# Kernel optimization log

Hardware: AMD Instinct MI355X
Metric: run time of the kernel (lower is better)

The kernel has to match this reference:

```python
import math
import jax
import jax.numpy as jnp
from jax import lax
import numpy as np

D_MODEL = 1024
BATCH = 16
SEQ = 2048
DEPTH = 2

CTX_LEN = 256
GRID_W = 64
N_BRANCHES = 4
BRANCH_WIDTH = 512
POOL_WIDTH = 512
POOL_GROUP = 128
POOL_WINDOWS = (2, 4, 8, 16)
SSD_HEADS = 8
SSD_HEADDIM = 64
SSD_INNER = SSD_HEADS * SSD_HEADDIM
SSD_GROUPS = 2
SSD_STATE = 64
SSD_XBC = SSD_INNER + 2 * SSD_GROUPS * SSD_STATE
SSD_CONV = 5
SSD_CHUNK = 128
DIFF_HEADS = 4
DIFF_DK = 64
DIFF_DV = 2 * DIFF_DK
DIFF_QK_WIDTH = DIFF_HEADS * 2 * DIFF_DK
DIFF_V_WIDTH = DIFF_HEADS * DIFF_DV
ATTN_BLOCK = 128
ROPE_BASE = 10000.0
SGU_WIDTH = 512
SGU_GROUPS = 4
SGU_GROUP_W = SGU_WIDTH // SGU_GROUPS
SGU_CHUNK = 128
N_EXPERTS = 16
EXPERT_FF = 512
EC_CAPACITY_FACTOR = 2
LN_EPS = 1e-5
ALPHA = (2 * DEPTH) ** 0.25
BETA = (8 * DEPTH) ** -0.25
PROJ_WIDTHS = (POOL_WIDTH, SSD_INNER, SSD_XBC, 2 * SSD_HEADS, DIFF_QK_WIDTH, DIFF_QK_WIDTH, DIFF_V_WIDTH, 2 * SGU_WIDTH)
IN_COLS = sum(PROJ_WIDTHS)


def layer_norm(x, g, b):
    xf = x.astype(jnp.float32)
    mu = jnp.mean(xf, axis=-1, keepdims=True)
    var = jnp.mean(jnp.square(xf - mu), axis=-1, keepdims=True)
    return ((xf - mu) * lax.rsqrt(var + LN_EPS) * g + b).astype(x.dtype)


def rms_norm(xf, g):
    return xf * lax.rsqrt(jnp.mean(jnp.square(xf), axis=-1, keepdims=True) + LN_EPS) * g


def modulate(x, shift, scale):
    return x * (1 + scale) + shift


def flip(t):
    return jnp.flip(t, axis=1)


def pool_mix(xp, pool_w, pool_scale):
    bsz, n, _ = xp.shape
    xf = xp.astype(jnp.float32)
    cs = jnp.concatenate([jnp.zeros((bsz, 1, POOL_WIDTH), jnp.float32), jnp.cumsum(xf, axis=1)], axis=1)
    t = jnp.arange(n)
    outs = []
    for g, w in enumerate(POOL_WINDOWS):
        lo = jnp.clip(t - w // 2, 0, n)
        hi = jnp.clip(t + w // 2, 0, n)
        csg = cs[:, :, g * POOL_GROUP:(g + 1) * POOL_GROUP]
        mean = (csg[:, hi] - csg[:, lo]) / (hi - lo).astype(jnp.float32)[None, :, None]
        outs.append(mean - xf[:, :, g * POOL_GROUP:(g + 1) * POOL_GROUP])
    pooled = jnp.stack(outs, axis=2).astype(xp.dtype)
    mixed = jnp.einsum('bngc,gcd->bngd', pooled, pool_w).reshape(bsz, n, POOL_WIDTH)
    return mixed * pool_scale


def depthwise_conv(x, w, b):
    ch = x.shape[-1]
    y = lax.conv_general_dilated(x, w[:, None, :].astype(x.dtype), window_strides=(1,),
                                 padding=[(SSD_CONV // 2, SSD_CONV // 2)],
                                 dimension_numbers=('NWC', 'WIO', 'NWC'), feature_group_count=ch)
    return y + b


def ssd_prep(xbc, dt_raw, conv_w, conv_b, dt_bias):
    bsz, n, _ = xbc.shape
    xbc = jax.nn.silu(depthwise_conv(xbc, conv_w, conv_b))
    xs, bm, cm = jnp.split(xbc, [SSD_INNER, SSD_INNER + SSD_GROUPS * SSD_STATE], axis=-1)
    dt = jax.nn.softplus(dt_raw.astype(jnp.float32).reshape(bsz, n, 2, SSD_HEADS) + dt_bias.astype(jnp.float32))
    return (xs.reshape(bsz, n, SSD_HEADS, SSD_HEADDIM),
            bm.reshape(bsz, n, SSD_GROUPS, SSD_STATE),
            cm.reshape(bsz, n, SSD_GROUPS, SSD_STATE),
            dt[:, :, 0], dt[:, :, 1])


def ssd_chunked(x, dt, a_neg, bmat, cmat, init_state, with_output):
    f32 = jnp.float32
    bsz, n, nh, hp = x.shape
    nc = n // SSD_CHUNK
    rep = nh // SSD_GROUPS
    xdt = (x.astype(f32) * dt[..., None]).reshape(bsz, nc, SSD_CHUNK, nh, hp)
    a_cs = jnp.cumsum((dt * a_neg).reshape(bsz, nc, SSD_CHUNK, nh).transpose(0, 3, 1, 2), axis=-1)
    bh = jnp.repeat(bmat.astype(f32), rep, axis=2).reshape(bsz, nc, SSD_CHUNK, nh, SSD_STATE)
    ch = jnp.repeat(cmat.astype(f32), rep, axis=2).reshape(bsz, nc, SSD_CHUNK, nh, SSD_STATE)
    decay_to_end = jnp.exp(a_cs[..., -1:] - a_cs)
    chunk_states = jnp.einsum('bclhn,bhcl,bclhp->bchpn', bh, decay_to_end, xdt)
    chunk_decay = jnp.exp(a_cs[..., -1])

    def carry_step(state, inp):
        s_k, d_k = inp
        return state * d_k[:, :, None, None] + s_k, state

    final, entering = lax.scan(carry_step, init_state,
                               (jnp.moveaxis(chunk_states, 1, 0), jnp.moveaxis(chunk_decay, 2, 0)))
    if not with_output:
        return None, final
    entering = jnp.moveaxis(entering, 0, 1)
    seg = a_cs[..., :, None] - a_cs[..., None, :]
    lower = jnp.tril(jnp.ones((SSD_CHUNK, SSD_CHUNK), dtype=bool))
    lmat = jnp.exp(jnp.where(lower, seg, -jnp.inf))
    scores = jnp.einsum('bclhn,bcshn->bhcls', ch, bh) * lmat
    y = (jnp.einsum('bhcls,bcshp->bclhp', scores, xdt)
         + jnp.einsum('bclhn,bchpn,bhcl->bclhp', ch, entering, jnp.exp(a_cs)))
    return y.reshape(bsz, n, nh, hp), final


def ssd_finish(y_f, y_b, xs, z, d_skip, g):
    bsz, n = z.shape[:2]
    y = y_f + y_b + d_skip.astype(jnp.float32)[:, None] * xs.astype(jnp.float32)
    y = y.reshape(bsz, n, SSD_INNER) * jax.nn.silu(z.astype(jnp.float32))
    return rms_norm(y, g.astype(jnp.float32)).astype(z.dtype)


def rotate(x, pos):
    half = x.shape[-1] // 2
    inv = ROPE_BASE ** (-jnp.arange(half, dtype=jnp.float32) / half)
    ang = pos.astype(jnp.float32)[:, None] * inv
    cos = jnp.cos(ang)[None, :, None, :]
    sin = jnp.sin(ang)[None, :, None, :]
    xf = x.astype(jnp.float32)
    x1, x2 = xf[..., :half], xf[..., half:]
    return jnp.concatenate([x1 * cos - x2 * sin, x1 * sin + x2 * cos], axis=-1).astype(x.dtype)


def axial_rope(x, rows, cols):
    half = x.shape[-1] // 2
    return jnp.concatenate([rotate(x[..., :half], rows), rotate(x[..., half:], cols)], axis=-1)


def diff_heads(q, rows, cols, use_rope):
    bsz, n, _ = q.shape
    q = q.reshape(bsz, n, DIFF_HEADS * 2, DIFF_DK)
    if use_rope:
        q = axial_rope(q, rows, cols)
    q = q.reshape(bsz, n, DIFF_HEADS, 2, DIFF_DK).transpose(0, 2, 3, 1, 4)
    return q[:, :, 0], q[:, :, 1]


def value_heads(v):
    bsz, n, _ = v.shape
    return v.reshape(bsz, n, DIFF_HEADS, DIFF_DV).transpose(0, 2, 1, 3)


def diff_attend(q1, q2, k1, k2, v, lam):
    scale = DIFF_DK ** -0.5
    s1 = jnp.einsum('bhqd,bhkd->bhqk', q1, k1).astype(jnp.float32) * scale
    s2 = jnp.einsum('bhqd,bhkd->bhqk', q2, k2).astype(jnp.float32) * scale
    a = jax.nn.softmax(s1, axis=-1) - lam * jax.nn.softmax(s2, axis=-1)
    return jnp.einsum('bhqk,bhkd->bhqd', a.astype(v.dtype), v)


def blocked_diff_attention(q1, q2, k1, k2, v, lam):
    bsz, nh, n, dk = q1.shape
    nb = n // ATTN_BLOCK

    def blocks(q):
        return q.reshape(bsz, nh, nb, ATTN_BLOCK, dk).transpose(2, 0, 1, 3, 4)

    out = lax.map(lambda qq: diff_attend(qq[0], qq[1], k1, k2, v, lam), (blocks(q1), blocks(q2)))
    return out.transpose(1, 2, 0, 3, 4).reshape(bsz, nh, n, DIFF_DV)


def diff_head_norm(o, g, lam_init):
    bsz, nh, n, dv = o.shape
    of = rms_norm(o.astype(jnp.float32), g.astype(jnp.float32)) * (1.0 - lam_init)
    return of.transpose(0, 2, 1, 3).reshape(bsz, n, nh * dv).astype(o.dtype)


def spatial_gating(uv, ln_g, ln_b, w_s, b_s):
    bsz, n, _ = uv.shape
    u, v = jnp.split(jax.nn.gelu(uv), 2, axis=-1)
    v = layer_norm(v, ln_g, ln_b)
    vg = v.reshape(bsz, n // SGU_CHUNK, SGU_CHUNK, SGU_GROUPS, SGU_GROUP_W)
    vm = jnp.einsum('gpq,bcqgd->bcpgd', w_s, vg) + b_s.T[None, None, :, :, None]
    return u * vm.reshape(bsz, n, SGU_WIDTH)


def merge_branches(h, branches, w_gate, w_branch, w_out):
    acc = jax.nn.sigmoid(h @ w_gate[0]) * (branches[0] @ w_branch[0])
    for k in range(1, N_BRANCHES):
        acc = acc + jax.nn.sigmoid(h @ w_gate[k]) * (branches[k] @ w_branch[k])
    return acc @ w_out


def token_mixer(h_lat, h_ctx, rows, cols, layer_idx, need_ctx, w_in, conv_w, conv_b, a_log, dt_bias,
                ssd_d, ssd_norm_g, diff_lambda, diff_norm_g, pool_w, pool_scale, sgu_ln_g, sgu_ln_b,
                sgu_w, sgu_b, w_gate, w_branch, w_out):
    offsets = np.cumsum(PROJ_WIDTHS)[:-1].tolist()
    pool_l, z_l, xbc_l, dt_l, q_l, k_l, v_l, uv_l = jnp.split(h_lat @ w_in, offsets, axis=-1)
    pool_c, z_c, xbc_c, dt_c, q_c, k_c, v_c, uv_c = jnp.split(h_ctx @ w_in, offsets, axis=-1)

    y_pool_l = pool_mix(pool_l, pool_w, pool_scale)

    a_neg = -jnp.exp(a_log.astype(jnp.float32))
    xs_c, bm_c, cm_c, dtf_c, dtb_c = ssd_prep(xbc_c, dt_c, conv_w, conv_b, dt_bias)
    zero = jnp.zeros((h_ctx.shape[0], SSD_HEADS, SSD_HEADDIM, SSD_STATE), jnp.float32)
    yf_c, sf_c = ssd_chunked(xs_c, dtf_c, a_neg[0], bm_c, cm_c, zero, need_ctx)
    yb_c, sb_c = ssd_chunked(flip(xs_c), flip(dtb_c), a_neg[1], flip(bm_c), flip(cm_c), zero, need_ctx)
    xs_l, bm_l, cm_l, dtf_l, dtb_l = ssd_prep(xbc_l, dt_l, conv_w, conv_b, dt_bias)
    yf_l, _ = ssd_chunked(xs_l, dtf_l, a_neg[0], bm_l, cm_l, sf_c, True)
    yb_l, _ = ssd_chunked(flip(xs_l), flip(dtb_l), a_neg[1], flip(bm_l), flip(cm_l), sb_c, True)
    y_ssd_l = ssd_finish(yf_l, flip(yb_l), xs_l, z_l, ssd_d, ssd_norm_g)

    lam_init = 0.8 - 0.6 * math.exp(-0.3 * layer_idx)
    dl = diff_lambda.astype(jnp.float32)
    lam = jnp.exp(jnp.sum(dl[0] * dl[1])) - jnp.exp(jnp.sum(dl[2] * dl[3])) + lam_init
    q1_l, q2_l = diff_heads(q_l, rows, cols, True)
    k1_l, k2_l = diff_heads(k_l, rows, cols, True)
    k1_c, k2_c = diff_heads(k_c, rows, cols, False)
    vh_l, vh_c = value_heads(v_l), value_heads(v_c)
    k1_all = jnp.concatenate([k1_l, k1_c], axis=2)
    k2_all = jnp.concatenate([k2_l, k2_c], axis=2)
    v_all = jnp.concatenate([vh_l, vh_c], axis=2)
    y_diff_l = diff_head_norm(blocked_diff_attention(q1_l, q2_l, k1_all, k2_all, v_all, lam), diff_norm_g, lam_init)

    y_sgu_l = spatial_gating(uv_l, sgu_ln_g, sgu_ln_b, sgu_w, sgu_b)

    y_lat = merge_branches(h_lat, (y_pool_l, y_ssd_l, y_diff_l, y_sgu_l), w_gate, w_branch, w_out)
# ... rest of the reference not shown
```

## Files before the change

kernel.hip:

```cpp
#include <hip/hip_runtime.h>
#include <hip/hip_cooperative_groups.h>
#include <cstdio>
#include <cstdint>
namespace cg = cooperative_groups;

typedef unsigned short u16;
using bf16x8 = __attribute__((ext_vector_type(8))) short;
using bf16x4 = __attribute__((ext_vector_type(4))) short;
using f32x4 = __attribute__((ext_vector_type(4))) float;
using u32x4 = __attribute__((ext_vector_type(4))) unsigned;

#define DI __device__ __forceinline__
#define MFMA16(a, b, c) __builtin_amdgcn_mfma_f32_16x16x32_bf16((a), (b), (c), 0, 0, 0)

constexpr int NB = 16, SEQ = 2048, CTXL = 256, SP = 2304, NTOK = NB * SP, DM = 1024;
constexpr int HROWS = 8 * SP;
constexpr int INC = 4368, INP = 4480;
constexpr int NFFN_LAT = 65536, NFFN_ALL = 73728;
constexpr float LN_EPS = 1e-5f;
constexpr float ALPHA = 1.41421356237309515f;
constexpr int SMEM_BYTES = 81920;
constexpr int NPHASE = 2 + 2 * (2 * 5 + 7);


constexpr size_t al256(size_t x) { return (x + 255) & ~(size_t)255; }
constexpr size_t U_ = (size_t)NTOK * 512 * 2;
constexpr size_t OFF_WinT = 0;
constexpr size_t OFF_WgT = OFF_WinT + al256((size_t)2 * INP * 1024 * 2);
constexpr size_t OFF_WbT = OFF_WgT + al256((size_t)2 * 4 * 1024 * 1024 * 2);
constexpr size_t OFF_WoT = OFF_WbT + al256((size_t)2 * 4 * 1024 * 512 * 2);
constexpr size_t OFF_poolT = OFF_WoT + al256((size_t)2 * 1024 * 1024 * 2);
constexpr size_t OFF_sguW = OFF_poolT + al256((size_t)2 * 4 * 128 * 128 * 2);
constexpr size_t OFF_mod = OFF_sguW + al256((size_t)2 * 4 * 128 * 128 * 2);
constexpr size_t OFF_rope = OFF_mod + al256((size_t)2 * 17 * 6144 * 4);
constexpr size_t OFF_lamv = OFF_rope + al256(64 * 16 * 2 * 4);
constexpr size_t OFF_bar = OFF_lamv + 256;
constexpr size_t OFF_aff = OFF_bar + 32768;
constexpr size_t OFF_rank = OFF_aff + al256((size_t)NTOK * 16 * 4);
constexpr size_t OFF_ssq = OFF_rank + al256((size_t)NTOK * 16 * 4);
constexpr size_t OFF_tokidx = OFF_ssq + al256((size_t)NTOK * 8 * 4);
constexpr size_t OFF_gatev = OFF_tokidx + al256((size_t)NFFN_ALL * 4);
constexpr size_t OFF_dtbuf = OFF_gatev + al256((size_t)NFFN_ALL * 4);
constexpr size_t OFF_decay = OFF_dtbuf + al256((size_t)HROWS * 16 * 4);
constexpr size_t OFF_H = OFF_decay + al256((size_t)8 * 2 * 8 * 18 * 4);
constexpr size_t OFF_Y = OFF_H + 2 * U_;
constexpr size_t OFF_xsT = OFF_Y;
constexpr size_t OFF_cstate = OFF_Y + U_ / 2;
constexpr size_t OFF_enter = OFF_Y + U_;
constexpr size_t OFF_bm = OFF_Y + U_ + U_ / 2;
constexpr size_t OFF_cm = OFF_bm + U_ / 8;
constexpr size_t OFF_bmT = OFF_cm + U_ / 8;
constexpr size_t OFF_RM = OFF_Y + 2 * U_;
constexpr size_t OFF_xp = OFF_RM;
constexpr size_t OFF_z = OFF_xp + U_ / 2;
constexpr size_t OFF_xbc = OFF_z + U_ / 2;
constexpr size_t OFF_o1 = OFF_xbc;
constexpr size_t OFF_q = OFF_xbc + (U_ / 4) * 3;
constexpr size_t OFF_k = OFF_q + U_ / 2;
constexpr size_t OFF_vT = OFF_k + U_ / 2;
constexpr size_t OFF_gvT = OFF_vT + U_ / 2;
constexpr size_t OFF_br0 = OFF_gvT + U_ / 2;
constexpr size_t OFF_br1 = OFF_br0 + U_;
constexpr size_t OFF_br2 = OFF_br1 + U_;
constexpr size_t OFF_br3 = OFF_br2 + U_;
constexpr size_t OFF_acc = OFF_RM;
constexpr size_t OFF_W13T = OFF_RM;
constexpr size_t OFF_W2T = OFF_W13T + (size_t)16 * 1024 * 1024 * 2;
constexpr size_t OFF_hid = OFF_W2T + (size_t)16 * 1024 * 512 * 2;
constexpr size_t OFF_ye = OFF_hid + (size_t)NFFN_ALL * 512 * 2;
constexpr size_t WS_MIX_END = OFF_br3 + U_;
constexpr size_t WS_FFN_END = OFF_ye + (size_t)NFFN_ALL * 1024 * 2;
constexpr size_t WS_NEED = WS_MIX_END > WS_FFN_END ? WS_MIX_END : WS_FFN_END;

struct Params {
  const float *x, *c, *ctx, *c_ctx, *w_mod, *b_mod, *w_in, *conv_w, *conv_b, *a_log, *dt_bias, *ssd_d, *ssd_norm_g,
      *diff_lambda, *diff_norm_g, *pool_w, *pool_scale, *sgu_ln_g, *sgu_ln_b, *sgu_w, *sgu_b, *w_gate, *w_branch, *w_out,
      *ln1_g, *ln1_b, *w_router, *w1, *w3, *w2, *ln2_g, *ln2_b;
  float* out;
  char* ws;
};

DI int TID() { int t = (int)__builtin_amdgcn_workitem_id_x(); asm volatile("" : "+v"(t)); return t; }
typedef __bf16 bf2_t __attribute__((ext_vector_type(2)));
typedef float f2_t __attribute__((ext_vector_type(2)));
typedef unsigned u32x2 __attribute__((ext_vector_type(2)));
DI unsigned pack2(float a, float b) { f2_t v = {a, b}; return __builtin_bit_cast(unsigned, __builtin_convertvector(v, bf2_t)); }
DI u16 f2bf(float x) { return (u16)(pack2(x, 0.f) & 0xffffu); }
DI float bf2f(u16 v) { return __uint_as_float(((unsigned)v) << 16); }
DI float bflo(unsigned p) { return __uint_as_float(p << 16); }
DI float bfhi(unsigned p) { return __uint_as_float(p & 0xffff0000u); }
DI float sigmoidf_(float x) { return __builtin_amdgcn_rcpf(1.f + __expf(-x)); }
DI float siluf_(float x) { return x * __builtin_amdgcn_rcpf(1.f + __expf(-x)); }
DI float geluf_(float x) { float y = 0.7978845608028654f * (x + 0.044715f * x * x * x); float t = 1.f - 2.f * __builtin_amdgcn_rcpf(__expf(2.f * y) + 1.f); return 0.5f * x * (1.f + t); }
DI float softplusf_(float x) { return x > 20.f ? x : log1pf(__expf(x)); }
DI bf16x4 pack4(float a, float b, float c, float d) { u32x2 r = {pack2(a, b), pack2(c, d)}; return __builtin_bit_cast(bf16x4, r); }
DI bf16x4 pack4v(f32x4 v) { return pack4(v[0], v[1], v[2], v[3]); }
DI float wave_sum(float v) { for (int o = 32; o > 0; o >>= 1) v += __shfl_xor(v, o); return v; }

template <int MI, int NI, bool SWAP, bool LOWREG = false>
DI void mma_lds(const u16* As, int lda, const u16* Bs, int ldb, int ksteps, f32x4 (&acc)[MI][NI], int fr, int fq) {
  for (int ks = 0; ks < ksteps; ++ks) {
    if (LOWREG) __builtin_amdgcn_sched_barrier(0);
    bf16x8 a[MI], b[NI];
#pragma unroll
    for (int m = 0; m < MI; ++m) a[m] = *(const bf16x8*)(As + (m * 16 + fr) * lda + ks * 32 + fq * 8);
#pragma unroll
    for (int n = 0; n < NI; ++n) b[n] = *(const bf16x8*)(Bs + (n * 16 + fr) * ldb + ks * 32 + fq * 8);
#pragma unroll
    for (int m = 0; m < MI; ++m)
#pragma unroll
      for (int n = 0; n < NI; ++n) acc[m][n] = SWAP ? MFMA16(b[n], a[m], acc[m][n]) : MFMA16(a[m], b[n], acc[m][n]);
  }
}

constexpr int LDT = 72;
template <int NI, bool SWAP, bool GATHER, bool PF2 = true>
DI void gemm_main(const u16* __restrict__ A, int lda, const int* __restrict__ aidx, int arow0, const u16* __restrict__ Bt, int ldb, int brow0,
                  int K, f32x4 (&acc)[4][NI], u16* smem) {
  constexpr int BN = NI * 32;
  constexpr int NBL = BN / 32;
  const int tid = TID(), wave = tid >> 6, lane = tid & 63, fr = lane & 15, fq = lane >> 4;
  const int wr = wave >> 1, wc = wave & 1;
  u16* As = smem;
  u16* Bs = smem + 2 * 128 * LDT;
  const int lr = tid >> 3, lc = (tid & 7) * 8;
  const u16* ap[4];
#pragma unroll
  for (int i = 0; i < 4; ++i) {
    int r = arow0 + lr + 32 * i;
    size_t rr = GATHER ? (size_t)aidx[r] : (size_t)r;
    ap[i] = A + rr * lda + lc;
  }
  const u16* bp = Bt + (size_t)(brow0 + lr) * ldb + lc;
  u32x4 ra0[4], rb0[NBL], ra1[4], rb1[NBL];
  const int nk = K / 64;
#define GLOAD(RA, RB, KO)                                                                   \
  {                                                                                         \
    _Pragma("unroll") for (int i = 0; i < 4; ++i) RA[i] = *(const u32x4*)(ap[i] + (KO));    \
    _Pragma("unroll") for (int i = 0; i < NBL; ++i) RB[i] = *(const u32x4*)(bp + (size_t)(32 * i) * ldb + (KO)); \
  }
#define SSTORE_A(RA, BUF) { _Pragma("unroll") for (int i = 0; i < 4; ++i) *(u32x4*)(As + (BUF) * 128 * LDT + (lr + 32 * i) * LDT + lc) = RA[i]; }
#define SSTORE_B(RB, BUF) { _Pragma("unroll") for (int i = 0; i < NBL; ++i) *(u32x4*)(Bs + (BUF) * BN * LDT + (lr + 32 * i) * LDT + lc) = RB[i]; }
#define SSTORE(RA, RB, BUF) { SSTORE_A(RA, BUF) SSTORE_B(RB, BUF) }
#define COMPUTE(BUF) mma_lds<4, NI, SWAP, !PF2>(As + (BUF) * 128 * LDT + wr * 64 * LDT, LDT, Bs + (BUF) * BN * LDT + wc * (NI * 16) * LDT, LDT, 2, acc, fr, fq)
#define COMPUTE_KS(BUF, KS) mma_lds<4, NI, SWAP, false>(As + (BUF) * 128 * LDT + wr * 64 * LDT + (KS) * 32, LDT, Bs + (BUF) * BN * LDT + wc * (NI * 16) * LDT + (KS) * 32, LDT, 1, acc, fr, fq)
  if (PF2) {
    GLOAD(ra0, rb0, 0);
    GLOAD(ra1, rb1, 64);
    __syncthreads();
    SSTORE(ra0, rb0, 0);
    __syncthreads();
    for (int kt = 0; kt < nk; kt += 2) {
      __builtin_amdgcn_iglp_opt(0);
      if (kt + 2 < nk) GLOAD(ra0, rb0, (kt + 2) * 64);
      COMPUTE_KS(0, 0);
      SSTORE_A(ra1, 1);
      COMPUTE_KS(0, 1);
      SSTORE_B(rb1, 1);
      __syncthreads();
      if (kt + 3 < nk) GLOAD(ra1, rb1, (kt + 3) * 64);
      COMPUTE_KS(1, 0);
      if (kt + 2 < nk) SSTORE_A(ra0, 0);
      COMPUTE_KS(1, 1);
      if (kt + 2 < nk) SSTORE_B(rb0, 0);
      __syncthreads();
    }
  } else {
    GLOAD(ra0, rb0, 0);
    __syncthreads();
    SSTORE(ra0, rb0, 0);
    __syncthreads();
    for (int kt = 0; kt < nk; kt += 2) {
      GLOAD(ra0, rb0, (kt + 1) * 64);
      COMPUTE(0);
      SSTORE(ra0, rb0, 1);
// ... 920 lines not shown
  for (;;) {
    const int it = wq_next(wq_ctr(P, ph), smem);
    if (it >= 144 * 12) break;
    ssd_prep_item(P, l, hb, it / 12, it % 12, smem);
  }
}

DI void ssd_state_item(const Params& P, int l, int hb, int item, char* smem) {
  const int tid = TID(), wave = tid >> 6, lane = tid & 63, fr = lane & 15, fq = lane >> 4;
  const int h = item & 7, jp = (item >> 3) % 18, bl = (item >> 3) / 18;
  const int mt = bl * 18 + jp;
  const int hrow0 = bl * SP + jp * 128;
  u16* At = (u16*)smem;
  u16* Bt = At + 64 * LDK;
  float* dts = (float*)(Bt + 64 * LDK);
  float* S = dts + 128;
  float* wgt = S + 128;
  __syncthreads();
  u32x4 xr[4];
  {
    const u16* bsrc = ((u16*)(P.ws + OFF_bmT)) + ((size_t)mt * 128 + (h >> 2) * 64) * 128;
    const u16* xsrc = ((u16*)(P.ws + OFF_xsT)) + ((size_t)mt * 512 + h * 64) * 128;
#pragma unroll
    for (int i = 0; i < 4; ++i) {
      int cid = tid + 256 * i; int r = cid >> 4, c8 = (cid & 15) * 8;
      *(u32x4*)(Bt + r * LDK + c8) = *(const u32x4*)(bsrc + (size_t)r * 128 + c8);
      xr[i] = *(const u32x4*)(xsrc + (size_t)r * 128 + c8);
    }
  }
  const int wr = wave >> 1, wc = wave & 1;
#pragma unroll 1
  for (int dir = 0; dir < 2; ++dir) {
    ssd_scalars(P, l, hrow0, h, dir, dts, S, wgt);
    const float total = (dir == 0) ? S[127] : S[0];
    __syncthreads();
    if (tid < 128) wgt[tid] = dts[tid] * __expf(total - S[tid]);
    __syncthreads();
#pragma unroll
    for (int i = 0; i < 4; ++i) {
      int cid = tid + 256 * i; int r = cid >> 4, c8 = (cid & 15) * 8;
      u32x4 o;
#pragma unroll
      for (int e2 = 0; e2 < 4; ++e2) o[e2] = pack2(bflo(xr[i][e2]) * wgt[c8 + 2 * e2], bfhi(xr[i][e2]) * wgt[c8 + 2 * e2 + 1]);
      *(u32x4*)(At + r * LDK + c8) = o;
    }
    __syncthreads();
    f32x4 acc[2][2];
#pragma unroll
    for (int m = 0; m < 2; ++m) { acc[m][0] = f32x4{0.f, 0.f, 0.f, 0.f}; acc[m][1] = f32x4{0.f, 0.f, 0.f, 0.f}; }
    mma_lds<2, 2, true>(At + wr * 32 * LDK, LDK, Bt + wc * 32 * LDK, LDK, 4, acc, fr, fq);
    u16* cs = ((u16*)(P.ws + OFF_cstate)) + (((size_t)(bl * 2 + dir) * 8 + h) * 18 + jp) * 4096;
#pragma unroll
    for (int m = 0; m < 2; ++m)
#pragma unroll
      for (int nn = 0; nn < 2; ++nn) *(bf16x4*)(cs + (wr * 32 + m * 16 + fr) * 64 + wc * 32 + nn * 16 + fq * 4) = pack4v(acc[m][nn]);
    if (tid == 0) ((float*)(P.ws + OFF_decay))[((bl * 2 + dir) * 8 + h) * 18 + jp] = __expf(total);
  }
}

DI void phase_carry(const Params& P) {
  const int total = 8 * 2 * 8 * 4096;
  for (int idx = blockIdx.x * 256 + TID(); idx < total; idx += gridDim.x * 256) {
    int pn = idx & 4095, bdh = idx >> 12;
    int dir = (bdh >> 3) & 1;
    const u16* __restrict__ cs = ((const u16*)(P.ws + OFF_cstate)) + (size_t)bdh * SSD_STATE_STRIDE + pn;
    u16* __restrict__ en = ((u16*)(P.ws + OFF_enter)) + (size_t)bdh * SSD_STATE_STRIDE + pn;
    const float* __restrict__ dc = ((const float*)(P.ws + OFF_decay)) + bdh * 18;
    float cv[18], dv[18];
#pragma unroll
    for (int jp = 0; jp < 18; ++jp) { cv[jp] = bf2f(cs[(size_t)jp * 4096]); dv[jp] = dc[jp]; }
    float state = 0.f;
    if (dir == 0) {
#pragma unroll
      for (int st = 0; st < 18; ++st) {
        const int jp = st < 2 ? 16 + st : st - 2;
        en[(size_t)jp * 4096] = f2bf(state);
        state = state * dv[jp] + cv[jp];
      }
    } else {
#pragma unroll
      for (int st = 0; st < 18; ++st) {
        const int jp = 17 - st;
        en[(size_t)jp * 4096] = f2bf(state);
        state = state * dv[jp] + cv[jp];
      }
    }
  }
}

DI void ssd_out_item(const Params& P, int l, int hb, int item, char* smem) {
  const int tid = TID(), wave = tid >> 6, lane = tid & 63, fr = lane & 15, fq = lane >> 4;
  const int h = item & 7, jp = (item >> 3) % 18, bl = (item >> 3) / 18;
  const bool lat = jp < 16;
  const int n = lat ? SEQ : CTXL;
  const int p0 = lat ? jp * 128 : (jp - 16) * 128;
  const int seqbase = bl * SP + (lat ? 0 : SEQ);
  const int hrow0 = bl * SP + jp * 128;
  u16* Cs = (u16*)smem;
  u16* xT = Cs + 128 * LDT;
  u16* Et = xT + 64 * LDK;
  u16* Un = Et + 64 * LDT;
  float* fs = (float*)(Un + 128 * LDK);
  float* dts = fs;
  float* S = fs + 128;
  float* tmp = fs + 256;
  const int grp = h >> 2;
  __syncthreads();
  {
    const int mt = bl * 18 + jp;
    const u16* csrc = ((u16*)(P.ws + OFF_cm)) + (size_t)hrow0 * 128 + grp * 64;
    const u16* bsrc = ((u16*)(P.ws + OFF_bm)) + (size_t)hrow0 * 128 + grp * 64;
    const u16* xsrc = ((u16*)(P.ws + OFF_xsT)) + ((size_t)mt * 512 + h * 64) * 128;
#pragma unroll
    for (int i = 0; i < 4; ++i) {
      int cid = tid + 256 * i;
      int r = cid >> 3, c8 = (cid & 7) * 8;
      *(u32x4*)(Cs + r * LDT + c8) = *(const u32x4*)(csrc + (size_t)r * 128 + c8);
      *(u32x4*)(Un + r * LDT + c8) = *(const u32x4*)(bsrc + (size_t)r * 128 + c8);
      int r2 = cid >> 4, c82 = (cid & 15) * 8;
      *(u32x4*)(xT + r2 * LDK + c82) = *(const u32x4*)(xsrc + (size_t)r2 * 128 + c82);
    }
  }
  __syncthreads();
  f32x4 cb[2][8];
#pragma unroll
  for (int m = 0; m < 2; ++m)
#pragma unroll
    for (int nn = 0; nn < 8; ++nn) cb[m][nn] = f32x4{0.f, 0.f, 0.f, 0.f};
  mma_lds<2, 8, false>(Cs + wave * 32 * LDT, LDT, Un, LDT, 2, cb, fr, fq);
  f32x4 yacc[2][4];
#pragma unroll
  for (int m = 0; m < 2; ++m)
#pragma unroll
    for (int nn = 0; nn < 4; ++nn) yacc[m][nn] = f32x4{0.f, 0.f, 0.f, 0.f};
#pragma unroll 1
  for (int dir = 0; dir < 2; ++dir) {
    __syncthreads();
    ssd_scalars(P, l, hrow0, h, dir, dts, S, tmp);
#pragma unroll
    for (int m = 0; m < 2; ++m)
#pragma unroll
      for (int j = 0; j < 4; ++j) {
        int lrow = wave * 32 + m * 16 + fq * 4 + j;
        float Sl = S[lrow];
#pragma unroll
        for (int nn = 0; nn < 8; ++nn) {
          int s = nn * 16 + fr;
          bool ok = dir == 0 ? (s <= lrow) : (s >= lrow);
          float coef = ok ? __expf(Sl - S[s]) * dts[s] : 0.f;
          Un[lrow * LDK + s] = f2bf(cb[m][nn][j] * coef);
        }
      }
    {
      const u16* en = ((u16*)(P.ws + OFF_enter)) + (((size_t)(bl * 2 + dir) * 8 + h) * 18 + jp) * 4096;
      for (int cid = tid; cid < 512; cid += 256) {
        int pr = cid >> 3, c8 = (cid & 7) * 8;
        *(u32x4*)(Et + pr * LDT + c8) = *(const u32x4*)(en + pr * 64 + c8);
      }
    }
    __syncthreads();
    mma_lds<2, 4, true>(Un + wave * 32 * LDK, LDK, xT, LDK, 4, yacc, fr, fq);
    f32x4 yi[2][4];
#pragma unroll
    for (int m = 0; m < 2; ++m)
#pragma unroll
      for (int nn = 0; nn < 4; ++nn) yi[m][nn] = f32x4{0.f, 0.f, 0.f, 0.f};
    mma_lds<2, 4, true>(Cs + wave * 32 * LDT, LDT, Et, LDT, 2, yi, fr, fq);
#pragma unroll
    for (int m = 0; m < 2; ++m) {
      float e = __expf(S[wave * 32 + m * 16 + fr]);
#pragma unroll
      for (int nn = 0; nn < 4; ++nn)
#pragma unroll
        for (int j = 0; j < 4; ++j) yacc[m][nn][j] += e * yi[m][nn][j];
    }
  }
  const float dsk = P.ssd_d[l * 8 + h];
  const float* gn = P.ssd_norm_g + l * 512 + h * 64;
#pragma unroll
  for (int m = 0; m < 2; ++m) {
    int lrow = wave * 32 + m * 16 + fr;
    float ss = 0.f;
#pragma unroll
    for (int nn = 0; nn < 4; ++nn) {
      int pc = nn * 16 + fq * 4;
      bf16x4 zz = *(const bf16x4*)(((u16*)(P.ws + OFF_z)) + (size_t)(hrow0 + lrow) * 512 + h * 64 + pc);
      float4 g4 = *(const float4*)(gn + pc);
      float gg[4] = {g4.x, g4.y, g4.z, g4.w};
      float o[4];
#pragma unroll
      for (int j = 0; j < 4; ++j) {
        float y = yacc[m][nn][j] + dsk * bf2f(xT[(pc + j) * LDK + lrow]);
        y *= siluf_(bf2f((u16)zz[j]));
        ss += y * y;
        o[j] = y * gg[j];
      }
      *(bf16x4*)(((u16*)(P.ws + OFF_br1)) + ((size_t)hb * HROWS + hrow0 + lrow) * 512 + h * 64 + pc) = pack4(o[0], o[1], o[2], o[3]);
    }
    ss += __shfl_xor(ss, 16);
    ss += __shfl_xor(ss, 32);
    if (fq == 0) ((float*)(P.ws + OFF_ssq))[((size_t)hb * HROWS + hrow0 + lrow) * 8 + h] = ss;
  }
}


DI void merge_tile(const Params& P, int l, int mt, int nt, char* smem) {
  const int row0 = mt * 128;
#pragma unroll 1
  for (int kq = 0; kq < 4; ++kq) {
    unsigned gp[4][4][2];
    {
      f32x4 g[4][4];
      zero_acc<4>(g);
      gemm_main<4, true, false, true>(((u16*)(P.ws + OFF_H)), DM, nullptr, row0, ((u16*)(P.ws + OFF_WgT)) + ((size_t)l * 4 + kq) * 1024 * 1024, 1024, nt * 128, 1024, g, (u16*)smem);
#pragma unroll
      for (int m = 0; m < 4; ++m)
#pragma unroll
        for (int n = 0; n < 4; ++n) {
          gp[m][n][0] = pack2(sigmoidf_(g[m][n][0]), sigmoidf_(g[m][n][1]));
          gp[m][n][1] = pack2(sigmoidf_(g[m][n][2]), sigmoidf_(g[m][n][3]));
        }
    }
    f32x4 bb[4][4];
    zero_acc<4>(bb);
    const u16* br = ((u16*)(P.ws + OFF_br0)) + (size_t)kq * (U_ / 2);
    gemm_main<4, true, false, false>(br, 512, nullptr, row0, ((u16*)(P.ws + OFF_WbT)) + ((size_t)l * 4 + kq) * 1024 * 512, 512, nt * 128, 512, bb, (u16*)smem);
    const int tid = TID(), wave = tid >> 6, lane = tid & 63, fr = lane & 15, fq = lane >> 4;
    const int wr = wave >> 1, wc = wave & 1;
#pragma unroll
    for (int m = 0; m < 4; ++m) {
      const int r = row0 + wr * 64 + m * 16 + fr;
      float rs = 1.f;
      if (kq == 1) {
        const float* sq = ((float*)(P.ws + OFF_ssq)) + (size_t)r * 8;
        float4 a = *(const float4*)sq, b = *(const float4*)(sq + 4);
        rs = rsqrtf((a.x + a.y + a.z + a.w + b.x + b.y + b.z + b.w) * (1.f / 512.f) + LN_EPS);
      }
#pragma unroll
      for (int n = 0; n < 4; ++n) {
        u32x2* dst = (u32x2*)(((u16*)(P.ws + OFF_acc)) + (size_t)r * DM + nt * 128 + wc * 64 + n * 16 + fq * 4);
        u32x2 prev = {0u, 0u};
        if (kq > 0) prev = *dst;
        const unsigned g0 = gp[m][n][0], g1 = gp[m][n][1];
        u32x2 o;
        o[0] = pack2(bflo(prev[0]) + bflo(g0) * bb[m][n][0] * rs, bfhi(prev[0]) + bfhi(g0) * bb[m][n][1] * rs);
        o[1] = pack2(bflo(prev[1]) + bflo(g1) * bb[m][n][2] * rs, bfhi(prev[1]) + bfhi(g1) * bb[m][n][3] * rs);
        *dst = o;
      }
    }
  }
}

DI void phase_merge(const Params& P, int l, char* smem, int ph) {
  const bool last = (l == 1);
  for (;;) {
    const int it = wq_next(wq_ctr(P, ph), smem);
    if (it >= 288 * 8) break;
    int mt = it / 8, nt = it % 8;
    if (last && (mt % 18) >= 16) continue;
    merge_tile(P, l, mt, nt, smem);
  }
}

DI void phase_outproj(const Params& P, int l, char* smem, int ph) {
  const bool last = (l == 1);
  const int tid = TID(), wave = tid >> 6, lane = tid & 63, fr = lane & 15, fq = lane >> 4;
  const int wr = wave >> 1, wc = wave & 1;
  for (;;) {
    const int it = wq_next(wq_ctr(P, ph), smem);
    if (it >= 288 * 8) break;
    int mt = it / 8, nt = it % 8;
    if (last && (mt % 18) >= 16) continue;
    f32x4 acc[4][4];
    zero_acc<4>(acc);
    gemm_main<4, true, false>(((u16*)(P.ws + OFF_acc)), DM, nullptr, mt * 128, ((u16*)(P.ws + OFF_WoT)) + (size_t)l * 1024 * 1024, 1024, nt * 128, 1024, acc, (u16*)smem);
#pragma unroll
    for (int m = 0; m < 4; ++m)
#pragma unroll
      for (int n = 0; n < 4; ++n) {
        int r = mt * 128 + wr * 64 + m * 16 + fr, c = nt * 128 + wc * 64 + n * 16 + fq * 4;
        *(bf16x4*)(((u16*)(P.ws + OFF_Y)) + (size_t)r * DM + c) = pack4v(acc[m][n]);
      }
  }
}

DI void phase_ffn1(const Params& P, int l, char* smem, int ph) {
  const bool last = (l == 1);
  const int tid = TID(), wave = tid >> 6, lane = tid & 63, fr = lane & 15, fq = lane >> 4;
  const int wr = wave >> 1, wc = wave & 1;
  const int nmt = last ? 512 : 576;
  for (;;) {
    const int it = wq_next(wq_ctr(P, ph), smem);
    if (it >= nmt * 8) break;
    int mt = it / 8, nt = it % 8;
    int R0 = mt * 128;
    int e = R0 < NFFN_LAT ? (R0 >> 8) & 15 : (R0 - NFFN_LAT) >> 9;
    f32x4 acc[4][4];
    zero_acc<4>(acc);
    gemm_main<4, true, true>(((u16*)(P.ws + OFF_H)), DM, ((int*)(P.ws + OFF_tokidx)), R0, ((u16*)(P.ws + OFF_W13T)) + (size_t)e * 1024 * 1024, 1024, nt * 128, 1024, acc, (u16*)smem);
#pragma unroll
    for (int m = 0; m < 4; ++m)
#pragma unroll
      for (int n2 = 0; n2 < 2; ++n2) {
        int r = R0 + wr * 64 + m * 16 + fr;
        int hc = (nt * 4 + wc * 2 + n2) * 16 + fq * 4;
        f32x4 a = acc[m][2 * n2], b = acc[m][2 * n2 + 1];
        *(bf16x4*)(((u16*)(P.ws + OFF_hid)) + (size_t)r * 512 + hc) = pack4(siluf_(a[0]) * b[0], siluf_(a[1]) * b[1], siluf_(a[2]) * b[2], siluf_(a[3]) * b[3]);
      }
  }
}
// ... 11 lines not shown
    int e = R0 < NFFN_LAT ? (R0 >> 8) & 15 : (R0 - NFFN_LAT) >> 9;
    f32x4 acc[4][4];
    zero_acc<4>(acc);
    gemm_main<4, true, false>(((u16*)(P.ws + OFF_hid)), 512, nullptr, R0, ((u16*)(P.ws + OFF_W2T)) + (size_t)e * 1024 * 512, 512, nt * 128, 512, acc, (u16*)smem);
#pragma unroll
    for (int m = 0; m < 4; ++m) {
      int r = R0 + wr * 64 + m * 16 + fr;
      float gt = ((float*)(P.ws + OFF_gatev))[r];
#pragma unroll
      for (int n = 0; n < 4; ++n) {
        int c = nt * 128 + wc * 64 + n * 16 + fq * 4;
        f32x4 v = acc[m][n];
        *(bf16x4*)(((u16*)(P.ws + OFF_ye)) + (size_t)r * DM + c) = pack4(v[0] * gt, v[1] * gt, v[2] * gt, v[3] * gt);
      }
    }
  }
}

DI void phase_mix2(const Params& P, int l, int hb, char* smem, int ph) {
  const bool last = (l == 1);
  const int nG = 576, nA = 576, nS = 1152, nP = 576;
  for (;;) {
    const int it = wq_next(wq_ctr(P, ph), smem);
    if (it >= nA + nG + nS + nP) break;
    if (it < nG) {
      const int mt = it >> 2, g = it & 3;
      if (last && (mt % 18) >= 16) continue;
      sgu_item(P, l, hb, mt, g, smem);
    } else if (it < nG + nA) {
      const int ia = it - nG;
      if (last && ia >= 512) continue;
      attn_item(P, l, hb, ia, smem);
    } else if (it < nA + nG + nS) {
      ssd_state_item(P, l, hb, it - nA - nG, smem);
    } else {
      const int t = it - nA - nG - nS;
      const int mt = t >> 2, g = t & 3;
      if (last && (mt % 18) >= 16) continue;
      pool_item(P, l, hb, mt, g, smem);
    }
  }
}

DI void phase_ssd_out(const Params& P, int l, int hb, char* smem, int ph) {
  const bool last = (l == 1);
  for (;;) {
    const int it = wq_next(wq_ctr(P, ph), smem);
    if (it >= 8 * 18 * 8) break;
    int jp = (it >> 3) % 18;
    if (last && jp >= 16) continue;
    ssd_out_item(P, l, hb, it, smem);
  }
}

#define XB_TMO      128
#define XB_XCNT(j)  (256  + 64 * (j))
#define XB_XSUB(j)  (1280 + 64 * (j))
#define XB_XGEN(j)  (2304 + 64 * (j))
#define XB_TOP      3328
#define XB_TOPGEN   3392
#define XCD_BAR_WORDS 3456
#define XB_SPIN_CAP (1u << 18)
#define LAS __attribute__((address_space(3)))

__device__ __forceinline__ unsigned xb_ld(unsigned* p)              { return __hip_atomic_load(p, __ATOMIC_RELAXED, __HIP_MEMORY_SCOPE_AGENT); }
__device__ __forceinline__ unsigned xb_add(unsigned* p, unsigned v) { return __hip_atomic_fetch_add(p, v, __ATOMIC_RELAXED, __HIP_MEMORY_SCOPE_AGENT); }
__device__ __forceinline__ unsigned xb_xcc_id() { return (unsigned)__builtin_amdgcn_s_getreg((3 << 11) | 20) & 0xFu; }
#define XB_SPIN(cond, bar) do { unsigned _sp = 0; while (cond) { __builtin_amdgcn_s_sleep(1); \
    if ((++_sp & 255u) == 0u) { if (xb_ld(&(bar)[XB_TMO])) break; if (_sp > XB_SPIN_CAP) { atomicAdd(&(bar)[XB_TMO], 1u); break; } } } } while (0)

struct XcdBarrier {
    unsigned* bar; unsigned x;
    volatile LAS unsigned* st;
};

__device__ __forceinline__ XcdBarrier xcd_barrier_post(unsigned* bar, volatile LAS unsigned* st) {
    XcdBarrier b; b.bar = bar; b.x = xb_xcc_id(); b.st = st;
    if (threadIdx.x == 0) (void)xb_add(&bar[XB_XCNT(b.x)], 1u);
    return b;
}
__device__ __forceinline__ void xcd_barrier_complete(unsigned* bar, unsigned x, unsigned& nloc, unsigned& nx) {
    const unsigned G = gridDim.x * gridDim.y * gridDim.z;
    unsigned sum, cnt, mine, sp = 0u;
    for (;;) {
        sum = 0u; cnt = 0u; mine = 0u;
#pragma unroll
        for (unsigned j = 0; j < 16; ++j) { const unsigned c = xb_ld(&bar[XB_XCNT(j)]); sum += c; cnt += (c > 0u) ? 1u : 0u; mine = (j == x) ? c : mine; }
        if (sum == G) break;
        __builtin_amdgcn_s_sleep(1);
        if ((++sp & 255u) == 0u) { if (xb_ld(&bar[XB_TMO])) break; if (sp > XB_SPIN_CAP) { atomicAdd(&bar[XB_TMO], 1u); break; } }
    }
    nloc = mine > 0u ? mine : 1u; nx = cnt > 0u ? cnt : 1u;
}

__device__ __forceinline__ void xcd_barrier(const XcdBarrier& b) {
    asm volatile("s_waitcnt vmcnt(0)" ::: "memory");
    __syncthreads();
    if (threadIdx.x == 0) {
        unsigned* bar = b.bar;
        __builtin_amdgcn_s_waitcnt(0);
        unsigned nloc = b.st[0], nx = b.st[1];
        if (nloc == 0u) { xcd_barrier_complete(bar, b.x, nloc, nx); b.st[0] = nloc; b.st[1] = nx; }
        const unsigned old = xb_add(&bar[XB_XSUB(b.x)], 1u);
        const unsigned gen = old / nloc;
        if (old + 1u == (gen + 1u) * nloc) {
            __builtin_amdgcn_fence(__ATOMIC_RELEASE, "agent");
            asm volatile("s_waitcnt vmcnt(0)" ::: "memory");
            const unsigned og = xb_add(&bar[XB_TOP], 1u);
            const unsigned tg = og / nx;
            if (og + 1u == (tg + 1u) * nx) xb_add(&bar[XB_TOPGEN], 1u);
            else XB_SPIN(xb_ld(&bar[XB_TOPGEN]) == tg, bar);
            __builtin_amdgcn_fence(__ATOMIC_ACQUIRE, "agent");
            xb_add(&bar[XB_XGEN(b.x)], 1u);
            asm volatile("s_waitcnt vmcnt(0)" ::: "memory");
        } else {
            XB_SPIN(xb_ld(&bar[XB_XGEN(b.x)]) == gen, bar);
            __builtin_amdgcn_fence(__ATOMIC_ACQUIRE, "agent");
            asm volatile("s_waitcnt vmcnt(0)" ::: "memory");
        }
    }
    __syncthreads();
}


template <bool COOP>
__global__ void __launch_bounds__(256, 2) mk_forward(Params P, int ph_begin, int ph_end) {
  __shared__ __attribute__((aligned(16))) char smem[SMEM_BYTES];
  int ph = 0;
  volatile LAS unsigned* xbst = (volatile LAS unsigned*)(smem + SMEM_BYTES - 16);
  XcdBarrier xb;
  if (COOP) {
    if (__builtin_amdgcn_workitem_id_x() == 0) { xbst[0] = 0u; xbst[1] = 0u; xbst[2] = 0u; xbst[3] = 0u; }
    __syncthreads();
    xb = xcd_barrier_post((unsigned*)(P.ws + OFF_bar), xbst);
  }
#define PHASE(code)                                         \
  {                                                         \
    if (ph >= ph_begin && ph < ph_end) { code; }            \
    ++ph;                                                   \
    if (COOP && ph > ph_begin && ph < ph_end) {             \
      if (ph == 1) cg::this_grid().sync();                  \
      else xcd_barrier(xb);                                 \
    }                                                       \
  }
  PHASE(phase_prologue(P, smem));
  PHASE(phase_h0(P));
#pragma unroll 1
  for (int l = 0; l < 2; ++l) {
#pragma unroll 1
    for (int hb = 0; hb < 2; ++hb) {
      PHASE(phase_proj(P, l, hb, smem, ph));
      PHASE(phase_ssd_prep(P, l, hb, smem, ph));
      PHASE(phase_mix2(P, l, hb, smem, ph));
      PHASE(phase_carry(P));
      PHASE(phase_ssd_out(P, l, hb, smem, ph));
    }
    PHASE(phase_merge(P, l, smem, ph));
    PHASE(phase_outproj(P, l, smem, ph));
    PHASE(phase_ln1(P, l, smem));
    PHASE(phase_topk(P, l, smem));
    PHASE(phase_ffn1(P, l, smem, ph));
    PHASE(phase_ffn2(P, l, smem, ph));
    PHASE(phase_ln2(P, l));
  }
#undef PHASE
}

#ifndef MK_COOP
#define MK_COOP 1
#endif

extern "C" void kernel_launch(void* const* d_in, const int* in_sizes, int n_in, void* d_out, int out_size, void* d_ws, size_t ws_size,
                              hipStream_t stream) {
  Params p{};
  const float* const* in = (const float* const*)d_in;
  p.x = in[0]; p.c = in[1]; p.ctx = in[2]; p.c_ctx = in[3]; p.w_mod = in[4]; p.b_mod = in[5]; p.w_in = in[6]; p.conv_w = in[7];
  p.conv_b = in[8]; p.a_log = in[9]; p.dt_bias = in[10]; p.ssd_d = in[11]; p.ssd_norm_g = in[12]; p.diff_lambda = in[13];
  p.diff_norm_g = in[14]; p.pool_w = in[15]; p.pool_scale = in[16]; p.sgu_ln_g = in[17]; p.sgu_ln_b = in[18]; p.sgu_w = in[19];
  p.sgu_b = in[20]; p.w_gate = in[21]; p.w_branch = in[22]; p.w_out = in[23]; p.ln1_g = in[24]; p.ln1_b = in[25]; p.w_router = in[26];
  p.w1 = in[27]; p.w3 = in[28]; p.w2 = in[29]; p.ln2_g = in[30]; p.ln2_b = in[31];
  p.out = (float*)d_out;
  p.ws = (char*)d_ws;
  if (WS_NEED > ws_size) { fprintf(stderr, "workspace too small: need %zu have %zu\n", (size_t)WS_NEED, ws_size); return; }

  static int grid_blocks = 0;
  if (!grid_blocks) {
    int dev = 0, cus = 0, per_cu = 0;
    hipGetDevice(&dev);
    hipDeviceGetAttribute(&cus, hipDeviceAttributeMultiprocessorCount, dev);
    (void)hipOccupancyMaxActiveBlocksPerMultiprocessor(&per_cu, mk_forward<(MK_COOP != 0)>, 256, 0);
    if (per_cu < 1) per_cu = 1;
    if (per_cu > 2) per_cu = 2;
    grid_blocks = cus * per_cu;
  }
#if MK_COOP
  hipMemsetAsync((char*)d_ws + OFF_bar, 0, 32768, stream);
  int b = 0, e = NPHASE;
  void* args[] = {&p, &b, &e};
  hipError_t err = hipLaunchCooperativeKernel((void*)mk_forward<true>, dim3(grid_blocks), dim3(256), args, 0, stream);
  if (err != hipSuccess) fprintf(stderr, "cooperative launch failed: %s (grid %d)\n", hipGetErrorString(err), grid_blocks);
#else
  for (int ph = 0; ph < NPHASE; ++ph) hipLaunchKernelGGL(mk_forward<false>, dim3(grid_blocks), dim3(256), 0, stream, p, ph, ph + 1);
#endif
}
```

Baseline: 6.105 ms.

## Fold SSD inter-chunk carry into ssd_out, removing carry phase and barrier

Drops the separate phase_carry pass that wrote each chunk's entering state to a workspace buffer. Each ssd_out block now rebuilds its entering state itself by scanning the preceding chunk states with their decay factors, reading cstate and decay directly. This removes one grid-wide phase and its barrier per half-batch per layer. In exchange, the per-block global reads and sequential scan work grow with chunk position and are repeated across blocks.

Measured after the change: 6.100 ms. About the same (-0.1%).

```diff
diff --git a/kernel.hip b/kernel.hip
--- a/kernel.hip
+++ b/kernel.hip
@@ -20,7 +20,7 @@
 constexpr float LN_EPS = 1e-5f;
 constexpr float ALPHA = 1.41421356237309515f;
 constexpr int SMEM_BYTES = 81920;
-constexpr int NPHASE = 2 + 2 * (2 * 5 + 7);
+constexpr int NPHASE = 2 + 2 * (2 * 4 + 7);
 
 
 constexpr size_t al256(size_t x) { return (x + 255) & ~(size_t)255; }
@@ -1247,10 +1247,37 @@
         }
       }
     {
-      const u16* en = ((u16*)(P.ws + OFF_enter)) + (((size_t)(bl * 2 + dir) * 8 + h) * 18 + jp) * 4096;
+      const u16* csb = ((u16*)(P.ws + OFF_cstate)) + ((size_t)(bl * 2 + dir) * 8 + h) * SSD_STATE_STRIDE;
+      const float* dcb = ((float*)(P.ws + OFF_decay)) + ((bl * 2 + dir) * 8 + h) * 18;
+      const int pos = dir == 0 ? (jp < 16 ? jp + 2 : jp - 16) : 17 - jp;
+#pragma unroll 1
       for (int cid = tid; cid < 512; cid += 256) {
-        int pr = cid >> 3, c8 = (cid & 7) * 8;
-        *(u32x4*)(Et + pr * LDT + c8) = *(const u32x4*)(en + pr * 64 + c8);
+        const int pr = cid >> 3, c8 = (cid & 7) * 8;
+        float st8[8];
+#pragma unroll
+        for (int e2 = 0; e2 < 8; ++e2) st8[e2] = 0.f;
+#pragma unroll 1
+        for (int s0 = 0; s0 < 18; s0 += 6) {
+          if (s0 >= pos) break;
+          u32x4 cv[6];
+          float dv[6];
+#pragma unroll
+          for (int u = 0; u < 6; ++u) {
+            const int s = s0 + u;
+            const int c = dir == 0 ? (s < 2 ? 16 + s : s - 2) : 17 - s;
+            cv[u] = u32x4{0u, 0u, 0u, 0u}; dv[u] = 1.f;
+            if (s < pos) { cv[u] = *(const u32x4*)(csb + (size_t)c * 4096 + pr * 64 + c8); dv[u] = dcb[c]; }
+          }
+#pragma unroll
+          for (int u = 0; u < 6; ++u)
+#pragma unroll
+            for (int e2 = 0; e2 < 4; ++e2) {
+              st8[2 * e2] = st8[2 * e2] * dv[u] + bflo(cv[u][e2]);
+              st8[2 * e2 + 1] = st8[2 * e2 + 1] * dv[u] + bfhi(cv[u][e2]);
+            }
+        }
+        u32x4 o = {pack2(st8[0], st8[1]), pack2(st8[2], st8[3]), pack2(st8[4], st8[5]), pack2(st8[6], st8[7])};
+        *(u32x4*)(Et + pr * LDT + c8) = o;
       }
     }
     __syncthreads();
@@ -1568,7 +1595,6 @@
       PHASE(phase_proj(P, l, hb, smem, ph));
       PHASE(phase_ssd_prep(P, l, hb, smem, ph));
       PHASE(phase_mix2(P, l, hb, smem, ph));
-      PHASE(phase_carry(P));
       PHASE(phase_ssd_out(P, l, hb, smem, ph));
     }
     PHASE(phase_merge(P, l, smem, ph));
```
